# Optimization experiments

Measured on AMD Instinct MI355X. Metric: run time of the kernel, lower is better.

Reference implementation:

```python
import math
import jax, jax.numpy as jnp
from jax import lax

D_MODEL = 1024
BATCH = 32
SEQ = 256
DEPTH = 4
DEC_BATCH = 8
DEC_SEQ = 4096
PAST_LEN = 256

GRID_W = 64
N_EVEN = (DEPTH + 1) // 2
N_ODD = DEPTH // 2
A_WIDTH = D_MODEL // 2
A_GROUPS = 4
A_CH = A_WIDTH // A_GROUPS
CHUNK = 128
B_WIDTH = D_MODEL // 2
HYENA_ORDER = 2
FILTER_BANDS = 16
FILTER_EMB = 2 * FILTER_BANDS + 1
FILTER_HIDDEN = 64
IN_EVEN = 2 * A_WIDTH + (HYENA_ORDER + 1) * B_WIDTH
MIX_EVEN = A_WIDTH + B_WIDTH
MLA_HEADS = 8
Q_RANK = D_MODEL // 2
KV_RANK = D_MODEL // 4
NOPE_DIM = 128
ROPE_DIM = 64
V_DIM = 128
QK_DIM = NOPE_DIM + ROPE_DIM
ROPE_BASE = 10000.0
Q_BLOCK = 128
D_FF = ((8 * D_MODEL // 3 + 127) // 128) * 128
EPS = 1e-6


def rmsnorm(x, g):
    xf = x.astype(jnp.float32)
    y = xf * lax.rsqrt(jnp.mean(xf * xf, axis=-1, keepdims=True) + EPS)
    return (y * g.astype(jnp.float32)).astype(x.dtype)


def dwconv3(x, w, b):
    xp = jnp.pad(x, ((0, 0), (1, 1), (0, 0)))
    return xp[:, :-2] * w[0] + xp[:, 1:-1] * w[1] + xp[:, 2:] * w[2] + b


def adaln(cond, w, b):
    m = jax.nn.silu(cond) @ w + b
    return jnp.split(m[:, None, :], 6, axis=-1)


def axial_rope(x, seq_len):
    rows = seq_len // GRID_W
    row = jnp.repeat(jnp.arange(rows), GRID_W)
    col = jnp.tile(jnp.arange(GRID_W), rows)
    half = ROPE_DIM // 2
    inv = 1.0 / (ROPE_BASE ** (jnp.arange(0, half, 2, dtype=jnp.float32) / half))

    def rot(xa, pos):
        ang = pos.astype(jnp.float32)[:, None] * inv[None]
        cos = jnp.cos(ang)[None, :, None, :]
        sin = jnp.sin(ang)[None, :, None, :]
        x1, x2 = jnp.split(xa.astype(jnp.float32), 2, axis=-1)
        return jnp.concatenate([x1 * cos - x2 * sin, x2 * cos + x1 * sin], axis=-1)

    xr, xc = jnp.split(x, 2, axis=-1)
    return jnp.concatenate([rot(xr, row), rot(xc, col)], axis=-1).astype(x.dtype)


def rope_heads(x, seq_len):
    return jnp.concatenate([x[..., :NOPE_DIM], axial_rope(x[..., NOPE_DIM:], seq_len)], axis=-1)


def hyena_filters(L, w1, b1, w2, b2, w3, freq, decay):
    f32 = jnp.float32
    t = jnp.arange(L, dtype=f32)
    tn = t / L
    bands = jnp.arange(1, FILTER_BANDS + 1, dtype=f32)
    ang = (2.0 * math.pi) * tn[:, None] * bands[None]
    z = jnp.concatenate([tn[:, None], jnp.sin(ang), jnp.cos(ang)], axis=-1)
    fr = freq.astype(f32)
    h = jnp.sin(fr * (z @ w1.astype(f32) + b1.astype(f32)))
    h = jnp.sin(fr * (h @ w2.astype(f32) + b2.astype(f32)))
    h = (h @ w3.astype(f32)).reshape(L, HYENA_ORDER, B_WIDTH)
    dist = jnp.abs(t - L // 2) / L
    h = h * jnp.exp(-jnp.abs(decay.astype(f32))[None] * dist[:, None, None])
    return h / (jnp.sum(jnp.abs(h), axis=0, keepdims=True) + EPS)


def long_conv(u, h, d):
    L = u.shape[1]
    n = 2 * L
    y = jnp.fft.irfft(jnp.fft.rfft(u, n=n, axis=1) * jnp.fft.rfft(h, n=n, axis=0)[None], n=n, axis=1)
    return y[:, L // 2: L // 2 + L] + u * d.astype(jnp.float32)


def even_mixer(h, P, i):
    B, L, _ = h.shape
    p = h @ P['mix_w_in'][i]
    u, v = jnp.split(jax.nn.gelu(p[..., :2 * A_WIDTH]), 2, axis=-1)
    v = v.reshape(B, L // CHUNK, CHUNK, A_GROUPS, A_CH)
    s = jnp.einsum('gpq,bnqgc->bnpgc', P['sgu_w'][i], v) + P['sgu_b'][i].T[None, None, :, :, None]
    a_out = u * s.reshape(B, L, A_WIDTH)
    xb = dwconv3(p[..., 2 * A_WIDTH:], P['hy_conv_w'][i], P['hy_conv_b'][i]).astype(jnp.float32)
    vb, x1, x2 = jnp.split(xb, 3, axis=-1)
    filt = hyena_filters(L, P['hy_f_w1'][i], P['hy_f_b1'][i], P['hy_f_w2'][i], P['hy_f_b2'][i],
                         P['hy_f_w3'][i], P['hy_f_freq'][i], P['hy_decay'][i])
    d = P['hy_d'][i]
    z = x1 * long_conv(vb, filt[:, 0], d[0])
    z = x2 * long_conv(z, filt[:, 1], d[1])
    return jnp.concatenate([a_out, z.astype(h.dtype)], axis=-1) @ P['mix_w_out'][i]


def mla_queries(h, P, j):
    B, L, _ = h.shape
    q = (rmsnorm(h @ P['mla_w_dq'][j], P['mla_q_norm'][j]) @ P['mla_w_uq'][j]).reshape(B, L, MLA_HEADS, QK_DIM)
    return rmsnorm(q, P['mla_q_head_norm'][j])


def mla_compress(h, P, j):
    dkv = h @ P['mla_w_dkv'][j]
    return rmsnorm(dkv[..., :KV_RANK], P['mla_kv_norm'][j]), dkv[..., KV_RANK:]


def mla_expand(ckv, krope, P, j):
    B, L, _ = ckv.shape
    kv = (ckv @ P['mla_w_ukv'][j]).reshape(B, L, MLA_HEADS, NOPE_DIM + V_DIM)
    k = jnp.concatenate([kv[..., :NOPE_DIM],
                         jnp.broadcast_to(krope[:, :, None, :], (B, L, MLA_HEADS, ROPE_DIM))], axis=-1)
    return rmsnorm(k, P['mla_k_head_norm'][j]), kv[..., NOPE_DIM:]


def block_attention(q, k, v):
    B, Lq, H, Dk = q.shape
    nb = Lq // Q_BLOCK
    scale = 1.0 / math.sqrt(Dk)
    qb = q.reshape(B, nb, Q_BLOCK, H, Dk).transpose(1, 0, 2, 3, 4)

    def one(qblk):
        s = jnp.einsum('bqhd,bkhd->bhqk', qblk, k).astype(jnp.float32) * scale
        pr = jax.nn.softmax(s, axis=-1)
        return jnp.einsum('bhqk,bkhd->bqhd', pr.astype(v.dtype), v)

    out = lax.map(one, qb)
    return out.transpose(1, 0, 2, 3, 4).reshape(B, Lq, H * v.shape[-1])


def conv_ffn(h, P, l):
    up = dwconv3(h @ P['ffn_w_up'][l], P['ffn_conv_w'][l], P['ffn_conv_b'][l])
    g, u = jnp.split(up, 2, axis=-1)
    return (jax.nn.silu(g) * u) @ P['ffn_w_down'][l]


def trunk(x, cond, P, ctx_cache):
    B, L, _ = x.shape
    latent = ctx_cache is not None
    new_ckv = []
    new_kr = []
    for l in range(DEPTH):
        sh1, sc1, g1, sh2, sc2, g2 = adaln(cond, P['ada_w'][l], P['ada_b'][l])
        h = rmsnorm(x, P['norm_g'][l, 0]) * (1.0 + sc1) + sh1
        if l % 2 == 0:
            out = even_mixer(h, P, l // 2)
        else:
            j = l // 2
            q = mla_queries(h, P, j)
            ckv, kr = mla_compress(h, P, j)
            k, v = mla_expand(ckv, kr, P, j)
            if latent:
                q = rope_heads(q, L)
                k = rope_heads(k, L)
                kc, vc = mla_expand(ctx_cache[0][:, j], ctx_cache[1][:, j], P, j)
                k = jnp.concatenate([k, kc], axis=1)
                v = jnp.concatenate([v, vc], axis=1)
            else:
                new_ckv.append(ckv)
                new_kr.append(kr)
            out = block_attention(q, k, v) @ P['mla_w_o'][j]
        x = x + g1 * out
        h = rmsnorm(x, P['norm_g'][l, 1]) * (1.0 + sc2) + sh2
        x = x + g2 * conv_ffn(h, P, l)
    return x, new_ckv, new_kr


def setup_inputs(seed: int = 0) -> dict:
    key = jax.random.key(seed)
    ks = iter(jax.random.split(key, 64))

    def nrm(shape, scale):
        return jax.random.normal(next(ks), shape, jnp.float32) * scale

    def gain(shape):
        return 1.0 + nrm(shape, 0.05)

    D = D_MODEL
    return {
        'x_prompt': nrm((BATCH, SEQ, D), 1.0),
        'x_sample': nrm((DEC_BATCH, DEC_SEQ, D), 1.0),
        'cache_ckv': nrm((DEC_BATCH, N_ODD, PAST_LEN, KV_RANK), 1.0),
        'cache_krope': nrm((DEC_BATCH, N_ODD, PAST_LEN, ROPE_DIM), 1.0),
        'c': nrm((DEC_BATCH, D), 1.0),
        'c_ctx': nrm((D,), 1.0),
        'ada_w': nrm((DEPTH, D, 6 * D), 0.5 * D ** -0.5),
        'ada_b': nrm((DEPTH, 6 * D), 0.02),
        'norm_g': gain((DEPTH, 2, D)),
        'mix_w_in': nrm((N_EVEN, D, IN_EVEN), D ** -0.5),
        'sgu_w': nrm((N_EVEN, A_GROUPS, CHUNK, CHUNK), CHUNK ** -0.5),
        'sgu_b': nrm((N_EVEN, A_GROUPS, CHUNK), 0.02),
        'hy_conv_w': nrm((N_EVEN, 3, (HYENA_ORDER + 1) * B_WIDTH), 3 ** -0.5),
        'hy_conv_b': nrm((N_EVEN, (HYENA_ORDER + 1) * B_WIDTH), 0.02),
        'hy_f_w1': nrm((N_EVEN, FILTER_EMB, FILTER_HIDDEN), FILTER_EMB ** -0.5),
        'hy_f_b1': nrm((N_EVEN, FILTER_HIDDEN), 0.02),
        'hy_f_w2': nrm((N_EVEN, FILTER_HIDDEN, FILTER_HIDDEN), FILTER_HIDDEN ** -0.5),
        'hy_f_b2': nrm((N_EVEN, FILTER_HIDDEN), 0.02),
        'hy_f_w3': nrm((N_EVEN, FILTER_HIDDEN, HYENA_ORDER * B_WIDTH), FILTER_HIDDEN ** -0.5),
        'hy_f_freq': 1.0 + nrm((N_EVEN, FILTER_HIDDEN), 0.1),
        'hy_decay': jax.random.uniform(next(ks), (N_EVEN, HYENA_ORDER, B_WIDTH), jnp.float32, 3.0, 15.0),
        'hy_d': nrm((N_EVEN, HYENA_ORDER, B_WIDTH), 0.1),
        'mix_w_out': nrm((N_EVEN, MIX_EVEN, D), MIX_EVEN ** -0.5),
        'mla_w_dq': nrm((N_ODD, D, Q_RANK), D ** -0.5),
        'mla_q_norm': gain((N_ODD, Q_RANK)),
        'mla_w_uq': nrm((N_ODD, Q_RANK, MLA_HEADS * QK_DIM), Q_RANK ** -0.5),
        'mla_w_dkv': nrm((N_ODD, D, KV_RANK + ROPE_DIM), D ** -0.5),
        'mla_kv_norm': gain((N_ODD, KV_RANK)),
        'mla_w_ukv': nrm((N_ODD, KV_RANK, MLA_HEADS * (NOPE_DIM + V_DIM)), KV_RANK ** -0.5),
        'mla_q_head_norm': gain((N_ODD, QK_DIM)),
        'mla_k_head_norm': gain((N_ODD, QK_DIM)),
        'mla_w_o': nrm((N_ODD, MLA_HEADS * V_DIM, D), (MLA_HEADS * V_DIM) ** -0.5),
        'ffn_w_up': nrm((DEPTH, D, 2 * D_FF), D ** -0.5),
        'ffn_conv_w': nrm((DEPTH, 3, 2 * D_FF), 3 ** -0.5),
        'ffn_conv_b': nrm((DEPTH, 2 * D_FF), 0.02),
        'ffn_w_down': nrm((DEPTH, D_FF, D), D_FF ** -0.5),
    }


def reference(x_prompt, x_sample, cache_ckv, cache_krope, c, c_ctx,
              ada_w, ada_b, norm_g,
              mix_w_in, sgu_w, sgu_b, hy_conv_w, hy_conv_b,
              hy_f_w1, hy_f_b1, hy_f_w2, hy_f_b2, hy_f_w3, hy_f_freq, hy_decay, hy_d, mix_w_out,
              mla_w_dq, mla_q_norm, mla_w_uq, mla_w_dkv, mla_kv_norm, mla_w_ukv,
              mla_q_head_norm, mla_k_head_norm, mla_w_o,
              ffn_w_up, ffn_conv_w, ffn_conv_b, ffn_w_down):
    P = {
        'ada_w': ada_w, 'ada_b': ada_b, 'norm_g': norm_g,
        'mix_w_in': mix_w_in, 'sgu_w': sgu_w, 'sgu_b': sgu_b,
        'hy_conv_w': hy_conv_w, 'hy_conv_b': hy_conv_b,
        'hy_f_w1': hy_f_w1, 'hy_f_b1': hy_f_b1, 'hy_f_w2': hy_f_w2, 'hy_f_b2': hy_f_b2,
        'hy_f_w3': hy_f_w3, 'hy_f_freq': hy_f_freq, 'hy_decay': hy_decay, 'hy_d': hy_d,
        'mix_w_out': mix_w_out,
        'mla_w_dq': mla_w_dq, 'mla_q_norm': mla_q_norm, 'mla_w_uq': mla_w_uq,
        'mla_w_dkv': mla_w_dkv, 'mla_kv_norm': mla_kv_norm, 'mla_w_ukv': mla_w_ukv,
        'mla_q_head_norm': mla_q_head_norm, 'mla_k_head_norm': mla_k_head_norm, 'mla_w_o': mla_w_o,
        'ffn_w_up': ffn_w_up, 'ffn_conv_w': ffn_conv_w, 'ffn_conv_b': ffn_conv_b, 'ffn_w_down': ffn_w_down,
    }
    y_prompt, ckv_list, kr_list = trunk(x_prompt, c_ctx[None, :], P, None)
    new_cache_ckv = jnp.stack(ckv_list, axis=1)
    new_cache_krope = jnp.stack(kr_list, axis=1)
# ... rest of the reference not shown
```

## Files before the change

kernel.hip:

```cpp
#include <hip/hip_runtime.h>
#include <hip/hip_cooperative_groups.h>
#include <cstdio>
namespace cg = cooperative_groups;

typedef unsigned short u16;
using bf16x8 = __attribute__((ext_vector_type(8))) short;
using f32x4 = __attribute__((ext_vector_type(4))) float;
using f32x16 = __attribute__((ext_vector_type(16))) float;
#define DI __device__ __forceinline__

constexpr int T = 40960;
constexpr int TP = 8192;
constexpr int TK = 43008;
constexpr float EPS = 1e-6f;
constexpr size_t LDS_BYTES = 139264;

constexpr size_t OFF_WMIXIN = 0;
constexpr size_t OFF_WMIXOUT = OFF_WMIXIN + (size_t)2 * 2560 * 1024 * 2;
constexpr size_t OFF_WDQKV = OFF_WMIXOUT + (size_t)2 * 1024 * 1024 * 2;
constexpr size_t OFF_WUQ = OFF_WDQKV + (size_t)2 * 1024 * 1024 * 2;
constexpr size_t OFF_WUKV = OFF_WUQ + (size_t)2 * 1536 * 512 * 2;
constexpr size_t OFF_WO = OFF_WUKV + (size_t)2 * 2048 * 256 * 2;
constexpr size_t OFF_WSGU = OFF_WO + (size_t)2 * 1024 * 1024 * 2;
constexpr size_t OFF_WUP = OFF_WSGU + (size_t)2 * 4 * 128 * 128 * 2;
// ... 26 lines not shown
  DI unsigned long long ld(int k) const {
    int off = PARM_OFF + 8 * k;
    asm volatile("" : "+v"(off));
    const unsigned long long v = *(const unsigned long long*)(smem + off);
    const unsigned lo = __builtin_amdgcn_readfirstlane((unsigned)v), hi = __builtin_amdgcn_readfirstlane((unsigned)(v >> 32));
    return ((unsigned long long)hi << 32) | lo;
  }
  DI const float* in(int k) const { return (const float*)(const __attribute__((address_space(1))) float*)ld(k); }
  DI float* out() const { return (float*)(__attribute__((address_space(1))) float*)ld(36); }
  DI char* ws() const { return (char*)(__attribute__((address_space(1))) char*)ld(37); }
};

DI int TIDX() { int t = (int)__builtin_amdgcn_workitem_id_x(); asm volatile("" : "+v"(t)); return t; }
DI u16 f2bf(float x) { unsigned u = __float_as_uint(x); u += 0x7fffu + ((u >> 16) & 1u); return (u16)(u >> 16); }
DI float bf2f(u16 h) { return __uint_as_float(((unsigned)h) << 16); }
DI unsigned pack2(float a, float b) { return (unsigned)f2bf(a) | ((unsigned)f2bf(b) << 16); }
DI uint2 pack4(float a, float b, float c, float d) { uint2 r; r.x = pack2(a, b); r.y = pack2(c, d); return r; }
DI float lo16(unsigned w) { return __uint_as_float(w << 16); }
DI float hi16(unsigned w) { return __uint_as_float(w & 0xffff0000u); }
DI float gelu_tanh(float x) { float y = 0.7978845608f * (x + 0.044715f * x * x * x); return x / (1.f + __expf(-2.f * y)); }
DI float silu(float x) { return x / (1.f + __expf(-x)); }
DI int condrow(int m) { return m < TP ? 0 : 1 + ((m - TP) >> 12); }
template <int MASK> DI float shx(float v, int lane) {
  if (MASK == 32) return __int_as_float(__builtin_amdgcn_ds_bpermute((lane ^ 32) << 2, __float_as_int(v)));
  return __int_as_float(__builtin_amdgcn_ds_swizzle(__float_as_int(v), (MASK << 10) | 0x1f));
}
DI float wave_sum(float v, int lane) {
  v += shx<32>(v, lane); v += shx<16>(v, lane); v += shx<8>(v, lane);
  v += shx<4>(v, lane); v += shx<2>(v, lane); v += shx<1>(v, lane); return v;
}
DI int opaque_i(int x) { asm volatile("" : "+s"(x)); return x; }
DI int first_unit(int base) { const int G = opaque_i((int)gridDim.x); int r = (int)blockIdx.x - (base % G); if (r < 0) r += G; return r; }
DI const float* xin_row(const PV& p, int l, int m) {
  if (l == 0) return m < TP ? p.in(0) + (size_t)m * 1024 : p.in(1) + (size_t)(m - TP) * 1024;
  return p.out() + (size_t)m * 1024;
}
// ... 216 lines not shown
    const float r = rsqrtf(ss * (1.f / 1024.f) + EPS);
    const float* mr = MOD + (size_t)(l * 9 + condrow(row)) * 6144 + part * 3072;
#pragma unroll
    for (int i = 0; i < 4; ++i) {
      const int k = (i * 64 + lane) * 4;
      const float4 gv = *(const float4*)(g + k), sh = *(const float4*)(mr + k), sc = *(const float4*)(mr + 1024 + k);
      const float a = v[i].x * r * gv.x * (1.f + sc.x) + sh.x;
      const float b = v[i].y * r * gv.y * (1.f + sc.y) + sh.y;
      const float c = v[i].z * r * gv.z * (1.f + sc.z) + sh.z;
      const float d = v[i].w * r * gv.w * (1.f + sc.w) + sh.w;
      *(uint2*)(H + (size_t)row * 1024 + k) = pack4(a, b, c, d);
    }
  }
}

template <bool SWAP, class Epi>
DI void gemm_tile(const u16* A, int lda, const u16* Bt, int ldb, int K, int m0, int n0, char* smem, Epi epi) {
  const int tid = TIDX(), lane = tid & 63, wid = tid >> 6;
  const int wm = wid >> 1, wn = wid & 1, fr = lane & 15, fq = lane >> 4;
  const int lrow = tid >> 3, kc = tid & 7;
  const u16* ga = A + (size_t)(m0 + lrow) * lda + kc * 8;
  const u16* gb = Bt + (size_t)(n0 + lrow) * ldb + kc * 8;
  const int soff = lrow * 128 + ((kc ^ (lrow & 7)) << 4);
  uint4 ra[4], rb[2];
  f32x4 acc[4][4];
#pragma unroll
  for (int i = 0; i < 4; ++i)
#pragma unroll
    for (int j = 0; j < 4; ++j) acc[i][j] = f32x4{0.f, 0.f, 0.f, 0.f};
  const int nk = K >> 6;
#pragma unroll
  for (int i = 0; i < 4; ++i) ra[i] = *(const uint4*)(ga + (size_t)(64 * i) * lda);
// ... 27 lines not shown
      for (int mi = 0; mi < 4; ++mi)
#pragma unroll
        for (int ni = 0; ni < 4; ++ni)
          acc[mi][ni] = SWAP ? __builtin_amdgcn_mfma_f32_16x16x32_bf16(bfv[ni], af[mi], acc[mi][ni], 0, 0, 0)
                             : __builtin_amdgcn_mfma_f32_16x16x32_bf16(af[mi], bfv[ni], acc[mi][ni], 0, 0, 0);
    }
    if (more) {
      char* da = smem + ((kt + 1) & 1) * 49152;
#pragma unroll
      for (int i = 0; i < 4; ++i) *(uint4*)(da + soff + i * 8192) = ra[i];
#pragma unroll
      for (int i = 0; i < 2; ++i) *(uint4*)(da + 32768 + soff + i * 8192) = rb[i];
    }
    __syncthreads();
  }
#pragma unroll
  for (int mi = 0; mi < 4; ++mi)
#pragma unroll
    for (int ni = 0; ni < 4; ++ni) {
      if (SWAP) epi(m0 + wm * 64 + mi * 16 + fr, n0 + wn * 64 + ni * 16 + fq * 4, acc[mi][ni]);
      else epi(m0 + wm * 64 + mi * 16 + fq * 4, n0 + wn * 64 + ni * 16 + fr, acc[mi][ni]);
    }
}

template <class F>
DI void for_tiles(int nM, int nN, int sm, int sn, F f) {
  if (gridDim.x == 256) {
    const int xcd = blockIdx.x & 7, slot = blockIdx.x >> 3;
    const int am = slot % sm, bn = slot / sm;
    const int nSN = (nN + sn - 1) / sn, nS = (nM / sm) * nSN;
    for (int st = xcd; st < nS; st += 8) {
      const int tm = (st / nSN) * sm + am, tn = (st % nSN) * sn + bn;
      if (tn < nN) f(tm, tn);
    }
  } else {
    for (int t = blockIdx.x; t < nM * nN; t += gridDim.x) f(t / nN, t % nN);
  }
}


#define LAS __attribute__((address_space(3)))
constexpr int G8_HTB = 128 * 64 * 2;
DI int g8_lds_byte(int r, int c) { const int st = (r >> 4) * 2 + (c >> 5), rr = r & 15, cc = c & 31, ob = rr * 64 + cc * 2; return st * 1024 + (ob ^ (((ob >> 9) & 1) << 5)); }
DI void g8_stage_rc(int b, int& R, int& C) { const int st = b / 1024, sb = b % 1024, swz = sb ^ (((sb >> 9) & 1) << 5); R = (st >> 1) * 16 + swz / 64; C = (st & 1) * 32 + (swz % 64) / 2; }
struct TileSched {
  int nN, nSN, nS, sm, sn, am, bn, xcd, G, c, nT;
  DI void init(int nM, int nN_, int sm_, int sn_) {
    nN = nN_; sm = sm_; sn = sn_; nSN = nN_ / sn_; nS = (nM / sm_) * nSN; nT = nM * nN_;
    G = gridDim.x; c = blockIdx.x; xcd = c & 7; const int slot = c >> 3; am = slot % sm_; bn = slot / sm_;
  }
  DI bool next(int i, int& pm, int& pn) const {
    if (G == 256) { const int st = xcd + 8 * i; if (st >= nS) return false; pm = (st / nSN) * sm + am; pn = (st % nSN) * sn + bn; return true; }
    const int L = i * G + c; if (L >= nT) return false; pm = L / nN; pn = L % nN; return true;
  }
};
template <class Epi>
DI void gemm8(char* smem, const u16* A, const u16* Bt, int K, const TileSched& S, const Epi& E) {
  LAS unsigned char* lds = (LAS unsigned char*)smem;
  const int tid = TIDX(), wid = __builtin_amdgcn_readfirstlane(tid >> 6), lane = tid & 63, wr = wid >> 2, wc = wid & 3, fr = lane & 15, fq = lane >> 4;
  const int nt = K / 64;
  unsigned voff[2];
#pragma unroll
  for (int i = 0; i < 2; ++i) { int R, C; g8_stage_rc(tid * 16 + i * 8192, R, C); voff[i] = (unsigned)(R * K + C) * 2u; }
  const size_t kstep = 128, hstep = (size_t)128 * K * 2, tstep = 2 * hstep;
  const unsigned ldsw = (unsigned)wid * 1024u;
  const int aoff = g8_lds_byte(wr * 64 + fr, fq * 8), boff = g8_lds_byte(wc * 32 + fr, fq * 8);
#define G8_SA(b, h) (((b) * 2 + (h)) * G8_HTB)
#define G8_SB(b, h) ((4 + (b) * 2 + (h)) * G8_HTB)
#define G8_STAGE(bufoff, gbase) do { _Pragma("unroll") for (int _i = 0; _i < 2; ++_i) \
    __builtin_amdgcn_global_load_lds((const unsigned*)((const char*)(gbase) + voff[_i]), (LAS unsigned*)(lds + (bufoff) + ldsw + _i * 8192), 16, 0, 0); } while (0)
#define G8_LDA(dst, b, h) do { _Pragma("unroll") for (int m = 0; m < 4; ++m) _Pragma("unroll") for (int k = 0; k < 2; ++k) dst[m][k] = *(const LAS bf16x8*)(lds + G8_SA(b, h) + aoff + m * 2048 + k * 1024); } while (0)
#define G8_LDB(dst, b, h) do { _Pragma("unroll") for (int n = 0; n < 2; ++n) _Pragma("unroll") for (int k = 0; k < 2; ++k) dst[n][k] = *(const LAS bf16x8*)(lds + G8_SB(b, h) + boff + n * 2048 + k * 1024); } while (0)
// ... 75 lines not shown
template <class F> struct ElemEpi {
  F f;
  DI void operator()(const f32x4 (&acc)[2][2][4][2], int pm, int pn, int wr, int wc, int fr, int fq) const {
    const int row0 = pm * 256 + wr * 64 + fr, col0 = pn * 256 + wc * 32 + 4 * fq;
#pragma unroll
    for (int ai = 0; ai < 2; ++ai)
#pragma unroll
      for (int m = 0; m < 4; ++m)
#pragma unroll
        for (int bj = 0; bj < 2; ++bj)
#pragma unroll
          for (int n = 0; n < 2; ++n) f(row0 + ai * 128 + m * 16, col0 + bj * 128 + n * 16, acc[ai][bj][m][n]);
  }
};
template <class F> DI ElemEpi<F> make_epi(F f) { return ElemEpi<F>{f}; }
template <class F>
DI void gemm8_job(char* smem, const u16* A, const u16* Bt, int K, int nM, int nN, int sm, int sn, F f) {
  TileSched S; S.init(nM, nN, sm, sn);
  gemm8(smem, A, Bt, K, S, make_epi(f));
}

DI void phase_mix_in(const PV& p, int i, char* smem) {
  const u16* H = (const u16*)(p.ws() + OFF_A + A_H);
  const u16* W = (const u16*)(p.ws() + OFF_WMIXIN) + (size_t)i * 2560 * 1024;
  u16* MIX = (u16*)(p.ws() + OFF_B + B_MIX);
  u16* VT = (u16*)(p.ws() + OFF_B + B_VT);
  u16* PRT = (u16*)(p.ws() + OFF_B + B_PRT);
  auto epi = [=](int m, int n, f32x4 v) {
    if (n < 512) {
      *(uint2*)(MIX + (size_t)m * 1024 + n) = pack4(gelu_tanh(v[0]), gelu_tanh(v[1]), gelu_tanh(v[2]), gelu_tanh(v[3]));
    } else if (n < 1024) {
      const int nn = n - 512, g = nn >> 7, c = nn & 127, chunk = m >> 7, q = m & 127;
      u16* b = VT + ((size_t)(g * 320 + chunk) * 128 + c) * 128 + q;
#pragma unroll
      for (int j = 0; j < 4; ++j) b[j * 128] = f2bf(gelu_tanh(v[j]));
    } else {
      const int cp = n - 1024;
      size_t off; int stride;
      if (m < TP) { off = (size_t)(m & ~255) * 1536 + (size_t)cp * 256 + (m & 255); stride = 256; }
      else { const int mm = m - TP; off = (size_t)(TP + (mm & ~4095)) * 1536 + (size_t)cp * 4096 + (mm & 4095); stride = 4096; }
#pragma unroll
      for (int j = 0; j < 4; ++j) PRT[off + (size_t)j * stride] = f2bf(v[j]);
    }
  };
  gemm8_job(smem, H, W, 1024, 160, 10, 16, 2, epi);
}

DI void phase_sgu(const PV& p, int i, char* smem) {
  const u16* VT = (const u16*)(p.ws() + OFF_B + B_VT);
  const u16* W = (const u16*)(p.ws() + OFF_WSGU) + (size_t)i * 4 * 16384;
  u16* MIX = (u16*)(p.ws() + OFF_B + B_MIX);
  const float* sb = p.in(11) + i * 512;
  for (int u = blockIdx.x; u < 640; u += gridDim.x) {
    const int g = u / 160, tm = u % 160;
    auto epi = [=](int m, int n, f32x4 v) {
      const int chunk = m >> 7, c = m & 127;
      const int t = chunk * 128 + n;
      const float bias = sb[g * 128 + n];
      u16* dst = MIX + (size_t)t * 1024 + g * 128 + c;
      const uint2 uu = *(const uint2*)dst;
      *(uint2*)dst = pack4(lo16(uu.x) * (v[0] + bias), hi16(uu.x) * (v[1] + bias), lo16(uu.y) * (v[2] + bias), hi16(uu.y) * (v[3] + bias));
    };
    gemm_tile<false>(VT + (size_t)g * 320 * 128 * 128, 128, W + (size_t)g * 16384, 128, 128, tm * 256, 0, smem, epi);
  }
}

DI size_t prt_off(int kind, int b, int cp) {
  return kind ? (size_t)(TP + b * 4096) * 1536 + (size_t)cp * 4096 : (size_t)(b * 256) * 1536 + (size_t)cp * 256;
}
DI size_t zt_off(int kind, int b, int c) {
  return kind ? (size_t)(TP + b * 4096) * 512 + (size_t)c * 4096 : (size_t)(b * 256) * 512 + (size_t)c * 256;
}
DI void phase_conv(const PV& p, int i, int ord, char* smem) {
  const int tid = TIDX(), lane = tid & 63, wid = tid >> 6;
  const u16* PRT = (const u16*)(p.ws() + OFF_B + B_PRT);
  const u16* FILT = (const u16*)(p.ws() + OFF_FILT);
  const u16* Z1 = (const u16*)(p.ws() + OFF_A + A_Z1);
  u16* ZO = (u16*)(p.ws() + OFF_A + (ord ? A_Z2 : A_Z1));
// ... 124 lines not shown
    __syncthreads();
    { const int c = tid >> 3, ch = tid & 7;
      *(uint4*)(tl + c * 72 + ch * 8) = *(const uint4*)(Z2 + zt_off(kind, b, c0 + c) + tl0 + ch * 8); }
    __syncthreads();
    { const int tr = tid >> 3, cc = (tid & 7) * 8;
      uint4 o;
      o.x = (unsigned)tl[(cc + 0) * 72 + tr] | ((unsigned)tl[(cc + 1) * 72 + tr] << 16);
      o.y = (unsigned)tl[(cc + 2) * 72 + tr] | ((unsigned)tl[(cc + 3) * 72 + tr] << 16);
      o.z = (unsigned)tl[(cc + 4) * 72 + tr] | ((unsigned)tl[(cc + 5) * 72 + tr] << 16);
      o.w = (unsigned)tl[(cc + 6) * 72 + tr] | ((unsigned)tl[(cc + 7) * 72 + tr] << 16);
      *(uint4*)(MIX + (size_t)(tt0 + tr) * 1024 + 512 + c0 + cc) = o; }
  }
  __syncthreads();
}

DI void phase_resid_gemm(const PV& p, int l, int lx, const u16* A, int K, const u16* W, int goff, char* smem) {
  const float* MOD = (const float*)(p.ws() + OFF_MOD);
  float* X = p.out();
  const float* x0 = p.in(0);
  const float* x1 = p.in(1);
  auto epi = [=](int m, int n, f32x4 v) {
    const float* xr = lx == 0 ? (m < TP ? x0 + (size_t)m * 1024 : x1 + (size_t)(m - TP) * 1024) : X + (size_t)m * 1024;
    const float4 xo = *(const float4*)(xr + n);
    const float4 g = *(const float4*)(MOD + (size_t)(l * 9 + condrow(m)) * 6144 + goff + n);
    float4 o; o.x = xo.x + g.x * v[0]; o.y = xo.y + g.y * v[1]; o.z = xo.z + g.z * v[2]; o.w = xo.w + g.w * v[3];
    *(float4*)(X + (size_t)m * 1024 + n) = o;
  };
  gemm8_job(smem, A, W, K, 160, 4, 8, 4, epi);
}

DI void phase_dqkv(const PV& p, int j, char* smem) {
  const u16* H = (const u16*)(p.ws() + OFF_A + A_H);
  const u16* W = (const u16*)(p.ws() + OFF_WDQKV) + (size_t)j * 1024 * 1024;
  u16* DQKV = (u16*)(p.ws() + OFF_B + B_DQKV);
  u16* KR = (u16*)(p.ws() + OFF_KR);
  float* okr = p.out() + 46137344;
  auto epi = [=](int m, int n, f32x4 v) {
    if (n < 832) {
      const uint2 pk = pack4(v[0], v[1], v[2], v[3]);
      *(uint2*)(DQKV + (size_t)m * 896 + n) = pk;
      if (n >= 768) {
        const int e = n - 768;
        *(uint2*)(KR + (size_t)m * 64 + e) = pk;
        if (m < TP) {
          float4 o; o.x = v[0]; o.y = v[1]; o.z = v[2]; o.w = v[3];
          *(float4*)(okr + ((size_t)((m >> 8) * 2 + j) * 256 + (m & 255)) * 64 + e) = o;
        }
      }
    }
  };
  gemm8_job(smem, H, W, 1024, 160, 4, 8, 4, epi);
}

DI void phase_mla_norms(const PV& p, int j) {
  const int tid_ = TIDX(); const int lane = tid_ & 63, wid = tid_ >> 6;
  const u16* DQKV = (const u16*)(p.ws() + OFF_B + B_DQKV);
  u16* QN = (u16*)(p.ws() + OFF_A + A_QN);
  u16* CKV = (u16*)(p.ws() + OFF_A + A_CKV);
  u16* KR = (u16*)(p.ws() + OFF_KR);
  float* ockv = p.out() + 41943040;
  const float* qn = p.in(24) + j * 512;
  const float* kvn = p.in(27) + j * 256;
  for (int t = blockIdx.x * 8 + wid; t < TK; t += gridDim.x * 8) {
    if (t < T) {
      const u16* row = DQKV + (size_t)t * 896;
      const uint4 a = *(const uint4*)(row + lane * 8);
// ... 23 lines not shown
      *(uint2*)(CKV + (size_t)t * 256 + lane * 4) = pack4(v.x, v.y, v.z, v.w);
      if (lane < 16) {
        const float4 w = *(const float4*)(p.in(3) + ((size_t)(b * 2 + j) * 256 + s) * 64 + lane * 4);
        *(uint2*)(KR + (size_t)t * 64 + lane * 4) = pack4(w.x, w.y, w.z, w.w);
      }
    }
  }
}

DI size_t vt_off(int m, int h, int d) {
  if (m < TP) return ((size_t)((m >> 8) * 8 + h) * 128 + d) * 256 + (m & 255);
  if (m < T) { const int mm = m - TP; return VT_SAMPLE_OFF + ((size_t)((mm >> 12) * 8 + h) * 128 + d) * 4352 + (mm & 4095); }
  const int mm = m - T;
  return VT_SAMPLE_OFF + ((size_t)((mm >> 8) * 8 + h) * 128 + d) * 4352 + 4096 + (mm & 255);
}
DI void phase_uq_ukv(const PV& p, int j, char* smem) {
  const u16* QN = (const u16*)(p.ws() + OFF_A + A_QN);
  const u16* CKV = (const u16*)(p.ws() + OFF_A + A_CKV);
  const u16* WQ = (const u16*)(p.ws() + OFF_WUQ) + (size_t)j * 1536 * 512;
  const u16* WKV = (const u16*)(p.ws() + OFF_WUKV) + (size_t)j * 2048 * 256;
  u16* Q = (u16*)(p.ws() + OFF_B + B_Q);
  u16* Kb = (u16*)(p.ws() + OFF_B + B_K);
  u16* Vt = (u16*)(p.ws() + OFF_B + B_V);
  auto epiq = [=](int m, int n, f32x4 v) { *(uint2*)(Q + (size_t)m * 1536 + n) = pack4(v[0], v[1], v[2], v[3]); };
  gemm8_job(smem, QN, WQ, 512, 160, 6, 16, 2, epiq);
  auto epikv = [=](int m, int n, f32x4 v) {
    const int h = n >> 8, r = n & 255;
    if (r < 128) {
      *(uint2*)(Kb + ((size_t)m * 8 + h) * 192 + r) = pack4(v[0], v[1], v[2], v[3]);
    } else {
      u16* dst = Vt + vt_off(m, h, r - 128);
      const size_t ls = m < TP ? 256 : 4352;
#pragma unroll
      for (int j = 0; j < 4; ++j) dst[(size_t)j * ls] = f2bf(v[j]);
    }
  };
  gemm8_job(smem, CKV, WKV, 256, 168, 8, 4, 8, epikv);
}

DI void phase_finalize(const PV& p, int j) {
  const int tid_ = TIDX(); const int lane = tid_ & 63, wid = tid_ >> 6;
  const int h = lane >> 3, l8 = lane & 7;
  u16* Q = (u16*)(p.ws() + OFF_B + B_Q);
  u16* Kb = (u16*)(p.ws() + OFF_B + B_K);
  const u16* KR = (const u16*)(p.ws() + OFF_KR);
  const float QSCALE = 1.4426950408889634f * 0.07216878364870322f;
  for (int u = blockIdx.x * 8 + wid; u < T + TK; u += gridDim.x * 8) {
    const bool isq = u < T;
    const int t = isq ? u : u - T;
    u16* base = isq ? Q + (size_t)t * 1536 + h * 192 : Kb + ((size_t)t * 8 + h) * 192;
    const float* hn = (isq ? p.in(29) : p.in(30)) + j * 192;
    float v[3][8];
// ... 57 lines not shown
  bf16x8 qf[12];
#pragma unroll
  for (int ks = 0; ks < 12; ++ks) qf[ks] = *(const bf16x8*)(Q + ((size_t)tq * 8 + h) * 192 + 16 * ks + 8 * hh);
  f32x16 oacc[4];
#pragma unroll
  for (int a = 0; a < 4; ++a)
#pragma unroll
    for (int r = 0; r < 16; ++r) oacc[a][r] = 0.f;
  float mrun = -INFINITY, lrun = 0.f;
  const int sw = (il >> 1) & 7;
  int ko[4], vo[8];
#pragma unroll
  for (int a = 0; a < 4; ++a) ko[a] = il * 384 + (((2 * a + hh) ^ sw) << 4);
#pragma unroll
  for (int c = 0; c < 8; ++c) vo[c] = il * 128 + 8 * hh + ((c ^ sw) << 4);
  uint4 rk0, rk1, rk2, rv0, rv1;
#define ATT_GLOAD(kt_)                                                                                         \
  {                                                                                                            \
    const int k0_ = (kt_) * 64;                                                                                \
    const int rowbase_ = kind ? (k0_ < 4096 ? TP + seq * 4096 + k0_ : T + seq * 256 + (k0_ - 4096)) : seq * 256 + k0_; \
    { const int id = tid, r = id / 24, ch = id - r * 24; rk0 = *(const uint4*)(Kb + ((size_t)(rowbase_ + r) * 8 + h) * 192 + ch * 8); }        \
    { const int id = tid + 512, r = id / 24, ch = id - r * 24; rk1 = *(const uint4*)(Kb + ((size_t)(rowbase_ + r) * 8 + h) * 192 + ch * 8); }  \
    { const int id = tid + 1024, r = id / 24, ch = id - r * 24; rk2 = *(const uint4*)(Kb + ((size_t)(rowbase_ + r) * 8 + h) * 192 + ch * 8); } \
    { const int id = tid, dd = id >> 3, ch = id & 7; rv0 = *(const uint4*)(vbase + (size_t)dd * Lk + k0_ + ch * 8); }                          \
    { const int id = tid + 512, dd = id >> 3, ch = id & 7; rv1 = *(const uint4*)(vbase + (size_t)dd * Lk + k0_ + ch * 8); }                    \
  }
#define ATT_SSTORE(s_)                                                                                         \
  {                                                                                                            \
    char* ks_ = smem + (s_) * 40960;                                                                           \
    { const int id = tid, r = id / 24, ch = id - r * 24; *(uint4*)(ks_ + r * 384 + (((ch & ~7) | ((ch & 7) ^ ((r >> 1) & 7))) << 4)) = rk0; }        \
    { const int id = tid + 512, r = id / 24, ch = id - r * 24; *(uint4*)(ks_ + r * 384 + (((ch & ~7) | ((ch & 7) ^ ((r >> 1) & 7))) << 4)) = rk1; }  \
    { const int id = tid + 1024, r = id / 24, ch = id - r * 24; *(uint4*)(ks_ + r * 384 + (((ch & ~7) | ((ch & 7) ^ ((r >> 1) & 7))) << 4)) = rk2; } \
    { const int id = tid, dd = id >> 3, ch = id & 7; *(uint4*)(ks_ + 24576 + dd * 128 + ((ch ^ ((dd >> 1) & 7)) << 4)) = rv0; }                      \
    { const int id = tid + 512, dd = id >> 3, ch = id & 7; *(uint4*)(ks_ + 24576 + dd * 128 + ((ch ^ ((dd >> 1) & 7)) << 4)) = rv1; }                \
  }
  __syncthreads();
  ATT_GLOAD(0) ATT_SSTORE(0)
  __syncthreads();
  for (int kt = 0; kt < nkt; ++kt) {
    const bool more = kt + 1 < nkt;
    if (more) ATT_GLOAD(kt + 1)
    const char* Ks = smem + (kt & 1) * 40960;
    const char* Vs = Ks + 24576;
#pragma unroll
    for (int st = 0; st < 2; ++st) {
      f32x16 s;
#pragma unroll
      for (int r = 0; r < 16; ++r) s[r] = 0.f;
#pragma unroll
      for (int ks = 0; ks < 12; ++ks) {
        const bf16x8 kf = *(const bf16x8*)(Ks + ko[ks & 3] + st * 12288 + (ks >> 2) * 128);
        s = __builtin_amdgcn_mfma_f32_32x32x16_bf16(kf, qf[ks], s, 0, 0, 0);
      }
      float mx = s[0];
#pragma unroll
      for (int r = 1; r < 16; ++r) mx = fmaxf(mx, s[r]);
      mx = fmaxf(mx, shx<32>(mx, lane));
      const float mnew = fmaxf(mrun, mx);
      const float alpha = __builtin_amdgcn_exp2f(mrun - mnew);
      mrun = mnew;
      float psum = 0.f;
#pragma unroll
      for (int r = 0; r < 16; ++r) { const float pv = __builtin_amdgcn_exp2f(s[r] - mnew); s[r] = pv; psum += pv; }
      lrun = lrun * alpha + psum;
#pragma unroll
      for (int a = 0; a < 4; ++a)
#pragma unroll
        for (int r = 0; r < 16; ++r) oacc[a][r] *= alpha;
#pragma unroll
      for (int sb = 0; sb < 2; ++sb) {
        union { bf16x8 v; unsigned w[4]; } pb;
#pragma unroll
        for (int w = 0; w < 4; ++w) pb.w[w] = pack2(s[8 * sb + 2 * w], s[8 * sb + 2 * w + 1]);
        const int c1 = 4 * st + 2 * sb;
#pragma unroll
        for (int dt = 0; dt < 4; ++dt) {
          union { bf16x8 v; uint2 h2[2]; } vf;
          vf.h2[0] = *(const uint2*)(Vs + vo[c1] + dt * 4096);
          vf.h2[1] = *(const uint2*)(Vs + vo[c1 + 1] + dt * 4096);
          oacc[dt] = __builtin_amdgcn_mfma_f32_32x32x16_bf16(vf.v, pb.v, oacc[dt], 0, 0, 0);
        }
      }
    }
    if (more) ATT_SSTORE((kt + 1) & 1)
    __syncthreads();
  }
  const float ltot = lrun + shx<32>(lrun, lane);
  const float inv = 1.f / ltot;
#pragma unroll
  for (int dt = 0; dt < 4; ++dt)
#pragma unroll
    for (int g = 0; g < 4; ++g) {
      const int d = dt * 32 + 8 * g + 4 * hh;
      *(uint2*)(O + (size_t)tq * 1024 + h * 128 + d) =
          pack4(oacc[dt][4 * g] * inv, oacc[dt][4 * g + 1] * inv, oacc[dt][4 * g + 2] * inv, oacc[dt][4 * g + 3] * inv);
    }
}
DI void phase_attention(const PV& p, char* smem) {
  const bool xmap = gridDim.x == 256;
  const int Gq = opaque_i((int)gridDim.x);
  const int nit = xmap ? 5 : (1280 + Gq - 1) / Gq;
// ... 54 lines not shown
          if ((m == 0 && fr < 2) || (m == 3 && fr >= 14)) {
            const int ri = m == 0 ? fr : fr - 12;
            u16* e = EDGE + (erow + ri) * 5632 + pn * 256 + wc * 32 + n * 16 + fq * 4;
            *(uint2*)e = pack4(acc[ai][0][m][n][0], acc[ai][0][m][n][1], acc[ai][0][m][n][2], acc[ai][0][m][n][3]);
            *(uint2*)(e + 128) = pack4(acc[ai][1][m][n][0], acc[ai][1][m][n][1], acc[ai][1][m][n][2], acc[ai][1][m][n][3]);
          }
        }
      }
    }
  }
};
DI void phase_ffn_up(const PV& p, int l, char* smem) {
  EpiFFN E;
  E.ACT = (u16*)(p.ws() + OFF_B + B_ACT); E.EDGE = (u16*)(p.ws() + OFF_EDGE);
  E.cw = p.in(33) + (size_t)l * 3 * 5632; E.cb = p.in(34) + (size_t)l * 5632;
  TileSched S; S.init(160, 22, 16, 2);
  gemm8(smem, (const u16*)(p.ws() + OFF_A + A_H), (const u16*)(p.ws() + OFF_WUP), 1024, S, E);
}
DI void phase_ffn_fix(const PV& p, int l) {
  const u16* EDGE = (const u16*)(p.ws() + OFF_EDGE);
  u16* ACT = (u16*)(p.ws() + OFF_B + B_ACT);
  const float* cw = p.in(33) + (size_t)l * 3 * 5632;
  const float* cb = p.in(34) + (size_t)l * 5632;
  const long gtid = (long)blockIdx.x * blockDim.x + TIDX(), gsz = (long)gridDim.x * blockDim.x;
  for (long idx = gtid; idx < (long)640 * 2 * 2816; idx += gsz) {
    const int a = (int)(idx % 2816), rr = (int)(idx / 2816), which = rr & 1, sidx = rr >> 1;
    const int t = sidx * 64 + (which ? 63 : 0);
    const int tb = which ? t + 1 : t;
    const bool seqb = tb < TP ? (tb & 255) == 0 : ((tb - TP) & 4095) == 0;
    if (seqb) continue;
    const int pc = (a >> 7) * 256 + (a & 127);
// ... 97 lines not shown
```

Before: 9.649 ms.

## Use hardware bf16 pack, async LDS loads in attention, compile-time tile schedules, custom epilogues

```diff
diff --git a/kernel.hip b/kernel.hip
--- a/kernel.hip
+++ b/kernel.hip
@@ -64,12 +64,12 @@
 DI int TIDX() { int t = (int)__builtin_amdgcn_workitem_id_x(); asm volatile("" : "+v"(t)); return t; }
 DI u16 f2bf(float x) { unsigned u = __float_as_uint(x); u += 0x7fffu + ((u >> 16) & 1u); return (u16)(u >> 16); }
 DI float bf2f(u16 h) { return __uint_as_float(((unsigned)h) << 16); }
-DI unsigned pack2(float a, float b) { return (unsigned)f2bf(a) | ((unsigned)f2bf(b) << 16); }
+DI unsigned pack2(float a, float b) { unsigned r; asm("v_cvt_pk_bf16_f32 %0, %1, %2" : "=v"(r) : "v"(a), "v"(b)); return r; }
 DI uint2 pack4(float a, float b, float c, float d) { uint2 r; r.x = pack2(a, b); r.y = pack2(c, d); return r; }
 DI float lo16(unsigned w) { return __uint_as_float(w << 16); }
 DI float hi16(unsigned w) { return __uint_as_float(w & 0xffff0000u); }
-DI float gelu_tanh(float x) { float y = 0.7978845608f * (x + 0.044715f * x * x * x); return x / (1.f + __expf(-2.f * y)); }
-DI float silu(float x) { return x / (1.f + __expf(-x)); }
+DI float gelu_tanh(float x) { const float y = x * (1.f + 0.044715f * x * x); return x * __builtin_amdgcn_rcpf(1.f + __builtin_amdgcn_exp2f(-2.302208198f * y)); }
+DI float silu(float x) { return x * __builtin_amdgcn_rcpf(1.f + __builtin_amdgcn_exp2f(-1.4426950409f * x)); }
 DI int condrow(int m) { return m < TP ? 0 : 1 + ((m - TP) >> 12); }
 template <int MASK> DI float shx(float v, int lane) {
   if (MASK == 32) return __int_as_float(__builtin_amdgcn_ds_bpermute((lane ^ 32) << 2, __float_as_int(v)));
@@ -316,8 +316,8 @@
   }
 }
 
-template <bool SWAP, class Epi>
-DI void gemm_tile(const u16* A, int lda, const u16* Bt, int ldb, int K, int m0, int n0, char* smem, Epi epi) {
+template <bool SWAP, class Epi, class Pre>
+DI void gemm_tile(const u16* A, int lda, const u16* Bt, int ldb, int K, int m0, int n0, char* smem, Epi epi, Pre pre) {
   const int tid = TIDX(), lane = tid & 63, wid = tid >> 6;
   const int wm = wid >> 1, wn = wid & 1, fr = lane & 15, fq = lane >> 4;
   const int lrow = tid >> 3, kc = tid & 7;
@@ -375,12 +375,20 @@
     }
     __syncthreads();
   }
+  uint2 pv[4][4];
 #pragma unroll
   for (int mi = 0; mi < 4; ++mi)
 #pragma unroll
     for (int ni = 0; ni < 4; ++ni) {
-      if (SWAP) epi(m0 + wm * 64 + mi * 16 + fr, n0 + wn * 64 + ni * 16 + fq * 4, acc[mi][ni]);
-      else epi(m0 + wm * 64 + mi * 16 + fq * 4, n0 + wn * 64 + ni * 16 + fr, acc[mi][ni]);
+      if (SWAP) pv[mi][ni] = pre(m0 + wm * 64 + mi * 16 + fr, n0 + wn * 64 + ni * 16 + fq * 4);
+      else pv[mi][ni] = pre(m0 + wm * 64 + mi * 16 + fq * 4, n0 + wn * 64 + ni * 16 + fr);
+    }
+#pragma unroll
+  for (int mi = 0; mi < 4; ++mi)
+#pragma unroll
+    for (int ni = 0; ni < 4; ++ni) {
+      if (SWAP) epi(m0 + wm * 64 + mi * 16 + fr, n0 + wn * 64 + ni * 16 + fq * 4, acc[mi][ni], pv[mi][ni]);
+      else epi(m0 + wm * 64 + mi * 16 + fq * 4, n0 + wn * 64 + ni * 16 + fr, acc[mi][ni], pv[mi][ni]);
     }
 }
 
@@ -404,19 +412,25 @@
 constexpr int G8_HTB = 128 * 64 * 2;
 DI int g8_lds_byte(int r, int c) { const int st = (r >> 4) * 2 + (c >> 5), rr = r & 15, cc = c & 31, ob = rr * 64 + cc * 2; return st * 1024 + (ob ^ (((ob >> 9) & 1) << 5)); }
 DI void g8_stage_rc(int b, int& R, int& C) { const int st = b / 1024, sb = b % 1024, swz = sb ^ (((sb >> 9) & 1) << 5); R = (st >> 1) * 16 + swz / 64; C = (st & 1) * 32 + (swz % 64) / 2; }
+template <int NM, int NN, int NN1, int SM1, int SN1, int SM2, int SN2>
 struct TileSched {
-  int nN, nSN, nS, sm, sn, am, bn, xcd, G, c, nT;
-  DI void init(int nM, int nN_, int sm_, int sn_) {
-    nN = nN_; sm = sm_; sn = sn_; nSN = nN_ / sn_; nS = (nM / sm_) * nSN; nT = nM * nN_;
-    G = gridDim.x; c = blockIdx.x; xcd = c & 7; const int slot = c >> 3; am = slot % sm_; bn = slot / sm_;
-  }
+  static constexpr int nSN1 = NN1 / SN1, nS1 = (NM / SM1) * nSN1, nSN2 = (NN - NN1) / SN2, nS2 = (NM / SM2) * nSN2, nT = NM * NN;
+  int c;
+  DI void init() { c = blockIdx.x; }
   DI bool next(int i, int& pm, int& pn) const {
-    if (G == 256) { const int st = xcd + 8 * i; if (st >= nS) return false; pm = (st / nSN) * sm + am; pn = (st % nSN) * sn + bn; return true; }
-    const int L = i * G + c; if (L >= nT) return false; pm = L / nN; pn = L % nN; return true;
+    if (gridDim.x == 256) {
+      const int xcd = c & 7, slot = c >> 3;
+      int st = xcd + 8 * i;
+      if (st < nS1) { pm = (st / nSN1) * SM1 + slot % SM1; pn = (st % nSN1) * SN1 + slot / SM1; return true; }
+      st -= nS1;
+      if (nS2 == 0 || st >= nS2) return false;
+      pm = (st / (nSN2 > 0 ? nSN2 : 1)) * SM2 + slot % SM2; pn = NN1 + (st % (nSN2 > 0 ? nSN2 : 1)) * SN2 + slot / SM2; return true;
+    }
+    const int L = i * (int)gridDim.x + c; if (L >= nT) return false; pm = L / NN; pn = L % NN; return true;
   }
 };
-template <class Epi>
-DI void gemm8(char* smem, const u16* A, const u16* Bt, int K, const TileSched& S, const Epi& E) {
+template <class Sched, class Epi>
+DI void gemm8(char* smem, const u16* A, const u16* Bt, int K, const Sched& S, const Epi& E) {
   LAS unsigned char* lds = (LAS unsigned char*)smem;
   const int tid = TIDX(), wid = __builtin_amdgcn_readfirstlane(tid >> 6), lane = tid & 63, wr = wid >> 2, wc = wid & 3, fr = lane & 15, fq = lane >> 4;
   const int nt = K / 64;
@@ -522,9 +536,9 @@
   }
 };
 template <class F> DI ElemEpi<F> make_epi(F f) { return ElemEpi<F>{f}; }
-template <class F>
-DI void gemm8_job(char* smem, const u16* A, const u16* Bt, int K, int nM, int nN, int sm, int sn, F f) {
-  TileSched S; S.init(nM, nN, sm, sn);
+template <int NM, int NN, int NN1, int SM1, int SN1, int SM2, int SN2, class F>
+DI void gemm8_job(char* smem, const u16* A, const u16* Bt, int K, F f) {
+  TileSched<NM, NN, NN1, SM1, SN1, SM2, SN2> S; S.init();
   gemm8(smem, A, Bt, K, S, make_epi(f));
 }
 
@@ -551,7 +565,7 @@
       for (int j = 0; j < 4; ++j) PRT[off + (size_t)j * stride] = f2bf(v[j]);
     }
   };
-  gemm8_job(smem, H, W, 1024, 160, 10, 16, 2, epi);
+  gemm8_job<160, 10, 8, 8, 4, 16, 2>(smem, H, W, 1024, epi);
 }
 
 DI void phase_sgu(const PV& p, int i, char* smem) {
@@ -561,15 +575,15 @@
   const float* sb = p.in(11) + i * 512;
   for (int u = blockIdx.x; u < 640; u += gridDim.x) {
     const int g = u / 160, tm = u % 160;
-    auto epi = [=](int m, int n, f32x4 v) {
+    auto epi = [=](int m, int n, f32x4 v, uint2 uu) {
       const int chunk = m >> 7, c = m & 127;
       const int t = chunk * 128 + n;
       const float bias = sb[g * 128 + n];
       u16* dst = MIX + (size_t)t * 1024 + g * 128 + c;
-      const uint2 uu = *(const uint2*)dst;
       *(uint2*)dst = pack4(lo16(uu.x) * (v[0] + bias), hi16(uu.x) * (v[1] + bias), lo16(uu.y) * (v[2] + bias), hi16(uu.y) * (v[3] + bias));
     };
-    gemm_tile<false>(VT + (size_t)g * 320 * 128 * 128, 128, W + (size_t)g * 16384, 128, 128, tm * 256, 0, smem, epi);
+    auto pre = [=](int m, int n) { return *(const uint2*)(MIX + (size_t)((m >> 7) * 128 + n) * 1024 + g * 128 + (m & 127)); };
+    gemm_tile<false>(VT + (size_t)g * 320 * 128 * 128, 128, W + (size_t)g * 16384, 128, 128, tm * 256, 0, smem, epi, pre);
   }
 }
 
@@ -724,19 +738,48 @@
   __syncthreads();
 }
 
+struct EpiResid {
+  float* X; const float* x0; const float* x1; const float* gate; int lx;
+  DI void operator()(const f32x4 (&acc)[2][2][4][2], int pm, int pn, int wr, int wc, int fr, int fq) const {
+    const int rowt = pm * 256, col0 = pn * 256 + wc * 32 + 4 * fq;
+    const float* gr = gate + (size_t)condrow(rowt) * 6144 + col0;
+    const float* xb = lx == 0 ? (rowt < TP ? x0 + (size_t)rowt * 1024 : x1 + (size_t)(rowt - TP) * 1024) : X + (size_t)rowt * 1024;
+    float4 g[2][2];
+#pragma unroll
+    for (int bj = 0; bj < 2; ++bj)
+#pragma unroll
+      for (int n = 0; n < 2; ++n) g[bj][n] = *(const float4*)(gr + bj * 128 + n * 16);
+#pragma unroll
+    for (int ai = 0; ai < 2; ++ai)
+#pragma unroll
+      for (int mh = 0; mh < 2; ++mh) {
+        float4 xo[2][2][2];
+#pragma unroll
+        for (int mm = 0; mm < 2; ++mm)
+#pragma unroll
+          for (int bj = 0; bj < 2; ++bj)
+#pragma unroll
+            for (int n = 0; n < 2; ++n)
+              xo[mm][bj][n] = *(const float4*)(xb + (size_t)(wr * 64 + fr + ai * 128 + (2 * mh + mm) * 16) * 1024 + col0 + bj * 128 + n * 16);
+#pragma unroll
+        for (int mm = 0; mm < 2; ++mm)
+#pragma unroll
+          for (int bj = 0; bj < 2; ++bj)
+#pragma unroll
+            for (int n = 0; n < 2; ++n) {
+              const f32x4 v = acc[ai][bj][2 * mh + mm][n];
+              const float4 x = xo[mm][bj][n], gg = g[bj][n];
+              float4 o; o.x = x.x + gg.x * v[0]; o.y = x.y + gg.y * v[1]; o.z = x.z + gg.z * v[2]; o.w = x.w + gg.w * v[3];
+              *(float4*)(X + (size_t)(rowt + wr * 64 + fr + ai * 128 + (2 * mh + mm) * 16) * 1024 + col0 + bj * 128 + n * 16) = o;
+            }
+      }
+  }
+};
 DI void phase_resid_gemm(const PV& p, int l, int lx, const u16* A, int K, const u16* W, int goff, char* smem) {
-  const float* MOD = (const float*)(p.ws() + OFF_MOD);
-  float* X = p.out();
-  const float* x0 = p.in(0);
-  const float* x1 = p.in(1);
-  auto epi = [=](int m, int n, f32x4 v) {
-    const float* xr = lx == 0 ? (m < TP ? x0 + (size_t)m * 1024 : x1 + (size_t)(m - TP) * 1024) : X + (size_t)m * 1024;
-    const float4 xo = *(const float4*)(xr + n);
-    const float4 g = *(const float4*)(MOD + (size_t)(l * 9 + condrow(m)) * 6144 + goff + n);
-    float4 o; o.x = xo.x + g.x * v[0]; o.y = xo.y + g.y * v[1]; o.z = xo.z + g.z * v[2]; o.w = xo.w + g.w * v[3];
-    *(float4*)(X + (size_t)m * 1024 + n) = o;
-  };
-  gemm8_job(smem, A, W, K, 160, 4, 8, 4, epi);
+  EpiResid E;
+  E.X = p.out(); E.x0 = p.in(0); E.x1 = p.in(1); E.gate = (const float*)(p.ws() + OFF_MOD) + (size_t)l * 9 * 6144 + goff; E.lx = lx;
+  TileSched<160, 4, 4, 8, 4, 32, 1> S; S.init();
+  gemm8(smem, A, W, K, S, E);
 }
 
 DI void phase_dqkv(const PV& p, int j, char* smem) {
@@ -759,7 +802,7 @@
       }
     }
   };
-  gemm8_job(smem, H, W, 1024, 160, 4, 8, 4, epi);
+  gemm8_job<160, 4, 4, 8, 4, 32, 1>(smem, H, W, 1024, epi);
 }
 
 DI void phase_mla_norms(const PV& p, int j) {
@@ -813,6 +856,29 @@
   const int mm = m - T;
   return VT_SAMPLE_OFF + ((size_t)((mm >> 8) * 8 + h) * 128 + d) * 4352 + 4096 + (mm & 255);
 }
+struct EpiKV {
+  u16* Kb; u16* Vt;
+  DI void operator()(const f32x4 (&acc)[2][2][4][2], int pm, int pn, int wr, int wc, int fr, int fq) const {
+    const int h = pn;
+#pragma unroll
+    for (int ai = 0; ai < 2; ++ai)
+#pragma unroll
+      for (int m = 0; m < 4; ++m) {
+        const int row = pm * 256 + ai * 128 + wr * 64 + m * 16 + fr;
+        u16* kd = Kb + ((size_t)row * 8 + h) * 192 + wc * 32 + 4 * fq;
+        const size_t ls = row < TP ? 256 : 4352;
+        u16* vd = Vt + vt_off(row, h, 0) + (size_t)(wc * 32 + 4 * fq) * ls;
+#pragma unroll
+        for (int n = 0; n < 2; ++n) {
+          const f32x4 k = acc[ai][0][m][n], v = acc[ai][1][m][n];
+          *(uint2*)(kd + n * 16) = pack4(k[0], k[1], k[2], k[3]);
+          const unsigned p01 = pack2(v[0], v[1]), p23 = pack2(v[2], v[3]);
+          u16* vv = vd + (size_t)(n * 16) * ls;
+          vv[0] = (u16)p01; vv[ls] = (u16)(p01 >> 16); vv[2 * ls] = (u16)p23; vv[3 * ls] = (u16)(p23 >> 16);
+        }
+      }
+  }
+};
 DI void phase_uq_ukv(const PV& p, int j, char* smem) {
   const u16* QN = (const u16*)(p.ws() + OFF_A + A_QN);
   const u16* CKV = (const u16*)(p.ws() + OFF_A + A_CKV);
@@ -822,19 +888,10 @@
   u16* Kb = (u16*)(p.ws() + OFF_B + B_K);
   u16* Vt = (u16*)(p.ws() + OFF_B + B_V);
   auto epiq = [=](int m, int n, f32x4 v) { *(uint2*)(Q + (size_t)m * 1536 + n) = pack4(v[0], v[1], v[2], v[3]); };
-  gemm8_job(smem, QN, WQ, 512, 160, 6, 16, 2, epiq);
-  auto epikv = [=](int m, int n, f32x4 v) {
-    const int h = n >> 8, r = n & 255;
-    if (r < 128) {
-      *(uint2*)(Kb + ((size_t)m * 8 + h) * 192 + r) = pack4(v[0], v[1], v[2], v[3]);
-    } else {
-      u16* dst = Vt + vt_off(m, h, r - 128);
-      const size_t ls = m < TP ? 256 : 4352;
-#pragma unroll
-      for (int j = 0; j < 4; ++j) dst[(size_t)j * ls] = f2bf(v[j]);
-    }
-  };
-  gemm8_job(smem, CKV, WKV, 256, 168, 8, 4, 8, epikv);
+  gemm8_job<160, 6, 4, 8, 4, 16, 2>(smem, QN, WQ, 512, epiq);
+  EpiKV E; E.Kb = Kb; E.Vt = Vt;
+  TileSched<168, 8, 8, 8, 4, 32, 1> S; S.init();
+  gemm8(smem, CKV, WKV, 256, S, E);
 }
 
 DI void phase_finalize(const PV& p, int j) {
@@ -922,64 +979,80 @@
   for (int a = 0; a < 4; ++a) ko[a] = il * 384 + (((2 * a + hh) ^ sw) << 4);
 #pragma unroll
   for (int c = 0; c < 8; ++c) vo[c] = il * 128 + 8 * hh + ((c ^ sw) << 4);
-  uint4 rk0, rk1, rk2, rv0, rv1;
-#define ATT_GLOAD(kt_)                                                                                         \
+  LAS unsigned char* lds = (LAS unsigned char*)smem;
+  unsigned kso[3], vso[2];
+#pragma unroll
+  for (int i = 0; i < 3; ++i) {
+    const int id = tid + 512 * i, r = id / 24, pc = id - r * 24;
+    const int ch = (pc & ~7) | ((pc & 7) ^ ((r >> 1) & 7));
+    kso[i] = (unsigned)(r * 3072 + ch * 16);
+  }
+#pragma unroll
+  for (int i = 0; i < 2; ++i) {
+    const int id = tid + 512 * i, dd = id >> 3, pc = id & 7;
+    const int ch = pc ^ ((dd >> 1) & 7);
+    vso[i] = (unsigned)(dd * Lk * 2 + ch * 16);
+  }
+  const unsigned ldst = (unsigned)(tid >> 6) * 1024u;
+#define ATT_STAGE(kt_, s_)                                                                                      \
   {                                                                                                            \
     const int k0_ = (kt_) * 64;                                                                                \
     const int rowbase_ = kind ? (k0_ < 4096 ? TP + seq * 4096 + k0_ : T + seq * 256 + (k0_ - 4096)) : seq * 256 + k0_; \
-    { const int id = tid, r = id / 24, ch = id - r * 24; rk0 = *(const uint4*)(Kb + ((size_t)(rowbase_ + r) * 8 + h) * 192 + ch * 8); }        \
-    { const int id = tid + 512, r = id / 24, ch = id - r * 24; rk1 = *(const uint4*)(Kb + ((size_t)(rowbase_ + r) * 8 + h) * 192 + ch * 8); }  \
-    { const int id = tid + 1024, r = id / 24, ch = id - r * 24; rk2 = *(const uint4*)(Kb + ((size_t)(rowbase_ + r) * 8 + h) * 192 + ch * 8); } \
-    { const int id = tid, dd = id >> 3, ch = id & 7; rv0 = *(const uint4*)(vbase + (size_t)dd * Lk + k0_ + ch * 8); }                          \
-    { const int id = tid + 512, dd = id >> 3, ch = id & 7; rv1 = *(const uint4*)(vbase + (size_t)dd * Lk + k0_ + ch * 8); }                    \
-  }
-#define ATT_SSTORE(s_)                                                                                         \
-  {                                                                                                            \
-    char* ks_ = smem + (s_) * 40960;                                                                           \
-    { const int id = tid, r = id / 24, ch = id - r * 24; *(uint4*)(ks_ + r * 384 + (((ch & ~7) | ((ch & 7) ^ ((r >> 1) & 7))) << 4)) = rk0; }        \
-    { const int id = tid + 512, r = id / 24, ch = id - r * 24; *(uint4*)(ks_ + r * 384 + (((ch & ~7) | ((ch & 7) ^ ((r >> 1) & 7))) << 4)) = rk1; }  \
-    { const int id = tid + 1024, r = id / 24, ch = id - r * 24; *(uint4*)(ks_ + r * 384 + (((ch & ~7) | ((ch & 7) ^ ((r >> 1) & 7))) << 4)) = rk2; } \
-    { const int id = tid, dd = id >> 3, ch = id & 7; *(uint4*)(ks_ + 24576 + dd * 128 + ((ch ^ ((dd >> 1) & 7)) << 4)) = rv0; }                      \
-    { const int id = tid + 512, dd = id >> 3, ch = id & 7; *(uint4*)(ks_ + 24576 + dd * 128 + ((ch ^ ((dd >> 1) & 7)) << 4)) = rv1; }                \
+    const char* kg_ = (const char*)(Kb + ((size_t)rowbase_ * 8 + h) * 192);                                     \
+    const char* vg_ = (const char*)(vbase + k0_);                                                              \
+    _Pragma("unroll") for (int i_ = 0; i_ < 3; ++i_)                                                           \
+      __builtin_amdgcn_global_load_lds((const unsigned*)(kg_ + kso[i_]), (LAS unsigned*)(lds + (s_) * 40960 + ldst + i_ * 8192), 16, 0, 0); \
+    _Pragma("unroll") for (int i_ = 0; i_ < 2; ++i_)                                                           \
+      __builtin_amdgcn_global_load_lds((const unsigned*)(vg_ + vso[i_]), (LAS unsigned*)(lds + (s_) * 40960 + 24576 + ldst + i_ * 8192), 16, 0, 0); \
   }
   __syncthreads();
-  ATT_GLOAD(0) ATT_SSTORE(0)
+  ATT_STAGE(0, 0)
+  asm volatile("s_waitcnt vmcnt(0)" ::: "memory");
   __syncthreads();
   for (int kt = 0; kt < nkt; ++kt) {
     const bool more = kt + 1 < nkt;
-    if (more) ATT_GLOAD(kt + 1)
+    if (more) ATT_STAGE(kt + 1, (kt + 1) & 1)
     const char* Ks = smem + (kt & 1) * 40960;
     const char* Vs = Ks + 24576;
+    f32x16 s2[2];
+    __builtin_amdgcn_s_setprio(1);
 #pragma unroll
     for (int st = 0; st < 2; ++st) {
-      f32x16 s;
-#pragma unroll
-      for (int r = 0; r < 16; ++r) s[r] = 0.f;
+#pragma unroll
+      for (int r = 0; r < 16; ++r) s2[st][r] = 0.f;
 #pragma unroll
       for (int ks = 0; ks < 12; ++ks) {
         const bf16x8 kf = *(const bf16x8*)(Ks + ko[ks & 3] + st * 12288 + (ks >> 2) * 128);
-        s = __builtin_amdgcn_mfma_f32_32x32x16_bf16(kf, qf[ks], s, 0, 0, 0);
-      }
-      float mx = s[0];
-#pragma unroll
-      for (int r = 1; r < 16; ++r) mx = fmaxf(mx, s[r]);
+        s2[st] = __builtin_amdgcn_mfma_f32_32x32x16_bf16(kf, qf[ks], s2[st], 0, 0, 0);
+      }
+    }
+    __builtin_amdgcn_s_setprio(0);
+#pragma unroll
+    for (int st = 0; st < 2; ++st) {
+      float mx = s2[st][0];
+#pragma unroll
+      for (int r = 1; r < 16; ++r) mx = fmaxf(mx, s2[st][r]);
       mx = fmaxf(mx, shx<32>(mx, lane));
       const float mnew = fmaxf(mrun, mx);
       const float alpha = __builtin_amdgcn_exp2f(mrun - mnew);
+      const bool changed = mnew != mrun;
       mrun = mnew;
       float psum = 0.f;
 #pragma unroll
-      for (int r = 0; r < 16; ++r) { const float pv = __builtin_amdgcn_exp2f(s[r] - mnew); s[r] = pv; psum += pv; }
+      for (int r = 0; r < 16; ++r) { const float pv = __builtin_amdgcn_exp2f(s2[st][r] - mnew); s2[st][r] = pv; psum += pv; }
       lrun = lrun * alpha + psum;
-#pragma unroll
-      for (int a = 0; a < 4; ++a)
-#pragma unroll
-        for (int r = 0; r < 16; ++r) oacc[a][r] *= alpha;
+      if (__builtin_amdgcn_ballot_w64(changed) != 0ull) {
+#pragma unroll
+        for (int a = 0; a < 4; ++a)
+#pragma unroll
+          for (int r = 0; r < 16; ++r) oacc[a][r] *= alpha;
+      }
+      __builtin_amdgcn_s_setprio(1);
 #pragma unroll
       for (int sb = 0; sb < 2; ++sb) {
         union { bf16x8 v; unsigned w[4]; } pb;
 #pragma unroll
-        for (int w = 0; w < 4; ++w) pb.w[w] = pack2(s[8 * sb + 2 * w], s[8 * sb + 2 * w + 1]);
+        for (int w = 0; w < 4; ++w) pb.w[w] = pack2(s2[st][8 * sb + 2 * w], s2[st][8 * sb + 2 * w + 1]);
         const int c1 = 4 * st + 2 * sb;
 #pragma unroll
         for (int dt = 0; dt < 4; ++dt) {
@@ -989,10 +1062,12 @@
           oacc[dt] = __builtin_amdgcn_mfma_f32_32x32x16_bf16(vf.v, pb.v, oacc[dt], 0, 0, 0);
         }
       }
-    }
-    if (more) ATT_SSTORE((kt + 1) & 1)
-    __syncthreads();
-  }
+      __builtin_amdgcn_s_setprio(0);
+    }
+    asm volatile("s_waitcnt vmcnt(0)" ::: "memory");
+    __syncthreads();
+  }
+#undef ATT_STAGE
   const float ltot = lrun + shx<32>(lrun, lane);
   const float inv = 1.f / ltot;
 #pragma unroll
@@ -1077,7 +1152,7 @@
   EpiFFN E;
   E.ACT = (u16*)(p.ws() + OFF_B + B_ACT); E.EDGE = (u16*)(p.ws() + OFF_EDGE);
   E.cw = p.in(33) + (size_t)l * 3 * 5632; E.cb = p.in(34) + (size_t)l * 5632;
-  TileSched S; S.init(160, 22, 16, 2);
+  TileSched<160, 22, 16, 8, 4, 16, 2> S; S.init();
   gemm8(smem, (const u16*)(p.ws() + OFF_A + A_H), (const u16*)(p.ws() + OFF_WUP), 1024, S, E);
 }
 DI void phase_ffn_fix(const PV& p, int l) {
```

Result: faster. 9.168 ms (-5.0%).
